# Performance work log

Hardware: AMD Instinct MI355X
Metric: run time of the kernel (lower is better)

Reference implementation:

```python
import math
import jax, jax.numpy as jnp
from jax import lax
import numpy as np

D_MODEL = 2048
BATCH = 4
SEQ = 2048
DEPTH = 2

CHUNK = 64
EPS = 1e-6
NEG_INF = -1e30

S5_WIDTH = D_MODEL // 4
S5_GROUP = 16
S5_GROUPS = S5_WIDTH // S5_GROUP
S5_STATE = 64

SSD_WIDTH = D_MODEL // 2
SSD_HEAD_DIM = 64
SSD_HEADS = SSD_WIDTH // SSD_HEAD_DIM
SSD_STATE = 128
SSD_GROUPS = 4
SSD_CONV = 4
SSD_CONV_DIM = SSD_WIDTH + 2 * SSD_GROUPS * SSD_STATE

ATT_WIDTH = D_MODEL // 4
ATT_HEAD_DIM = 64
ATT_HEADS = ATT_WIDTH // ATT_HEAD_DIM
IDX_HEADS = 8
IDX_DIM = 64
TOPK = 256
Q_BLOCK = 128
N_BUCKETS = 32
MAX_DISTANCE = 128
ATT_SCALE = ATT_HEAD_DIM ** -0.5
IDX_W_SCALE = (IDX_HEADS * IDX_DIM) ** -0.5

D_MIX = S5_WIDTH + SSD_WIDTH + ATT_WIDTH
IN_SPLITS = (S5_WIDTH, S5_WIDTH,
             SSD_WIDTH, SSD_CONV_DIM, SSD_HEADS,
             ATT_WIDTH, ATT_HEAD_DIM, ATT_HEAD_DIM,
             IDX_HEADS * IDX_DIM, IDX_DIM, IDX_HEADS,
             ATT_WIDTH)
D_IN = sum(IN_SPLITS)


def rmsnorm(x, w):
    xf = x.astype(jnp.float32)
    y = xf * lax.rsqrt(jnp.mean(xf * xf, axis=-1, keepdims=True) + EPS)
    return (y * w.astype(jnp.float32)).astype(x.dtype)


def s5_combine(e1, e2):
    a1r, a1i, b1r, b1i = e1
    a2r, a2i, b2r, b2i = e2
    ar = a2r * a1r - a2i * a1i
    ai = a2r * a1i + a2i * a1r
    br = a2r * b1r - a2i * b1i + b2r
    bi = a2r * b1i + a2i * b1r + b2i
    return ar, ai, br, bi


def s5_mixer(u, A_re, A_im, log_dt, B_re, B_im, C_re, C_im, D, glu_w, glu_b):
    b, L, _ = u.shape
    ug = u.reshape(b, L, S5_GROUPS, S5_GROUP)
    dt = jnp.exp(log_dt)[:, None]
    lre = jnp.minimum(A_re, -1e-4)
    lim = A_im
    mag = jnp.exp(lre * dt)
    lbr = mag * jnp.cos(lim * dt)
    lbi = mag * jnp.sin(lim * dt)
    nr, ni = lbr - 1.0, lbi
    den = lre * lre + lim * lim
    fr = (nr * lre + ni * lim) / den
    fi = (ni * lre - nr * lim) / den
    bbr = fr[..., None] * B_re - fi[..., None] * B_im
    bbi = fr[..., None] * B_im + fi[..., None] * B_re
    bu_r = jnp.einsum('blgc,gpc->blgp', ug, bbr)
    bu_i = jnp.einsum('blgc,gpc->blgp', ug, bbi)
    a_r = jnp.broadcast_to(lbr[None, None], bu_r.shape)
    a_i = jnp.broadcast_to(lbi[None, None], bu_i.shape)
    _, _, xr, xi = lax.associative_scan(s5_combine, (a_r, a_i, bu_r, bu_i), axis=1)
    y = (jnp.einsum('blgp,gcp->blgc', xr, C_re) - jnp.einsum('blgp,gcp->blgc', xi, C_im)
         + D * ug)
    y = jax.nn.gelu(y.reshape(b, L, S5_WIDTH))
    return y * jax.nn.sigmoid(jnp.einsum('ble,ef->blf', y, glu_w) + glu_b)


def causal_depthwise_conv(x, w, bias):
    k = w.shape[0]
    out = lax.conv_general_dilated(x, w[:, None, :], window_strides=(1,), padding=[(k - 1, 0)],
                                   dimension_numbers=('NWC', 'WIO', 'NWC'),
                                   feature_group_count=x.shape[-1])
    return out + bias


def segsum(a):
    t = a.shape[-1]
    ar = jnp.broadcast_to(a[..., :, None], a.shape + (t,))
    strict = jnp.tril(jnp.ones((t, t), dtype=bool), -1)
    ss = jnp.cumsum(jnp.where(strict, ar, 0), axis=-2)
    return jnp.where(jnp.tril(jnp.ones((t, t), dtype=bool)), ss, -jnp.inf)


def ssd_chunked(xd, a, Bm, Cm):
    b, L, h, p = xd.shape
    n = Bm.shape[-1]
    nc = L // CHUNK
    xc = xd.reshape(b, nc, CHUNK, h, p)
    Bc = Bm.reshape(b, nc, CHUNK, h, n)
    Cc = Cm.reshape(b, nc, CHUNK, h, n)
    ac = jnp.moveaxis(a.reshape(b, nc, CHUNK, h), 3, 1)
    a_cs = jnp.cumsum(ac, axis=-1)
    scores = jnp.einsum('bclhn,bcshn->bhcls', Cc, Bc) * jnp.exp(segsum(ac))
    y_diag = jnp.einsum('bhcls,bcshp->bclhp', scores, xc)
    decay_to_end = jnp.exp(a_cs[..., -1:] - a_cs)
    chunk_states = jnp.einsum('bclhn,bhcl,bclhp->bchpn', Bc, decay_to_end, xc)
    chunk_decay = jnp.exp(a_cs[..., -1])

    def carry_state(state, inp):
        st, dec = inp
        return (state * dec[..., None, None] + st).astype(state.dtype), state

    init = jnp.zeros((b, h, p, n), xd.dtype)
    _, prev = lax.scan(carry_state, init,
                       (jnp.moveaxis(chunk_states, 1, 0), jnp.moveaxis(chunk_decay, 2, 0)))
    prev = jnp.moveaxis(prev, 0, 1)
    y_off = jnp.einsum('bclhn,bchpn,bhcl->bclhp', Cc, prev, jnp.exp(a_cs))
    return (y_diag + y_off).reshape(b, L, h, p)


def ssd_mixer(z, xbc, dt_raw, conv_w, conv_b, dt_bias, A_log, D, norm_w):
    b, L, _ = z.shape
    xbc = jax.nn.silu(causal_depthwise_conv(xbc, conv_w, conv_b))
    xs, Bm, Cm = jnp.split(xbc, [SSD_WIDTH, SSD_WIDTH + SSD_GROUPS * SSD_STATE], axis=-1)
    xs = xs.reshape(b, L, SSD_HEADS, SSD_HEAD_DIM)
    rep = SSD_HEADS // SSD_GROUPS
    Bm = jnp.repeat(Bm.reshape(b, L, SSD_GROUPS, SSD_STATE), rep, axis=2)
    Cm = jnp.repeat(Cm.reshape(b, L, SSD_GROUPS, SSD_STATE), rep, axis=2)
    dt = jax.nn.softplus(dt_raw + dt_bias)
    a = dt * (-jnp.exp(A_log))
    y = ssd_chunked(xs * dt[..., None], a, Bm, Cm) + xs * D[:, None]
    y = y.reshape(b, L, SSD_WIDTH)
    return rmsnorm(y * jax.nn.silu(z), norm_w)


def t5_bucket(rel):
    nb = N_BUCKETS // 2
    max_exact = nb // 2
    ret = jnp.where(rel > 0, nb, 0)
    n = jnp.abs(rel)
    nf = jnp.maximum(n, 1).astype(jnp.float32)
    large = max_exact + (jnp.log(nf / max_exact) / math.log(MAX_DISTANCE / max_exact)
                         * (nb - max_exact)).astype(jnp.int32)
    large = jnp.minimum(large, nb - 1)
    return ret + jnp.where(n < max_exact, n, large)


def gather_rows(src, idx):
    return jax.vmap(lambda s, i: s[i])(src, idx)


def dsa_attention(q, k, v, qi, ki, wi, rel_bias):
    b, L, h, dh = q.shape
    n_sel = min(TOPK, L // 4)
    nblk = L // Q_BLOCK
    key_chunk = jnp.arange(L) // CHUNK

    def to_blocks(arr):
        return jnp.moveaxis(arr.reshape((b, nblk, Q_BLOCK) + arr.shape[2:]), 1, 0)

    def one_block(args):
        qb, qib, wb, blk = args
        t = blk * Q_BLOCK + jnp.arange(Q_BLOCK)
        qc = t // CHUNK
        idx_logits = jnp.einsum('bqhd,bsd->bqhs', qib, ki).astype(jnp.float32)
        score = jnp.einsum('bqhs,bqh->bqs', jax.nn.relu(idx_logits), wb.astype(jnp.float32))
        admissible = key_chunk[None, :] <= qc[:, None]
        score = jnp.where(admissible[None], score, NEG_INF)
        _, sel = lax.top_k(score, n_sel)
        valid = (sel // CHUNK) <= qc[None, :, None]
        k_sel = gather_rows(k, sel)
        v_sel = gather_rows(v, sel)
        logits = jnp.einsum('bqhd,bqkd->bqhk', qb, k_sel).astype(jnp.float32) * ATT_SCALE
        bias = rel_bias[t5_bucket(sel - t[None, :, None])]
        logits = logits + jnp.moveaxis(bias, -1, 2).astype(jnp.float32)
        logits = jnp.where(valid[:, :, None, :], logits, NEG_INF)
        p = jax.nn.softmax(logits, axis=-1).astype(v.dtype)
        return jnp.einsum('bqhk,bqkd->bqhd', p, v_sel)

    out = lax.map(one_block, (to_blocks(q), to_blocks(qi), to_blocks(wi * IDX_W_SCALE),
                              jnp.arange(nblk)))
    return jnp.moveaxis(out, 0, 1).reshape(b, L, h * dh)


def setup_inputs(seed: int = 0) -> dict:
    key = jax.random.key(seed)
    ks = jax.random.split(key, 24)
    f32 = jnp.float32

    def nrm(k, shape, s):
        return s * jax.random.normal(k, shape, f32)

    x = jax.random.normal(ks[0], (BATCH, SEQ, D_MODEL), f32)
    norm_w = 1.0 + nrm(ks[1], (DEPTH, D_MODEL), 0.02)
    w_in = nrm(ks[2], (DEPTH, D_MODEL, D_IN), D_MODEL ** -0.5)
    n_idx = jnp.arange(S5_STATE, dtype=f32)
    s5_A_re = -0.5 + nrm(ks[3], (DEPTH, S5_GROUPS, S5_STATE), 0.01)
    s5_A_im = math.pi * n_idx + nrm(ks[4], (DEPTH, S5_GROUPS, S5_STATE), 0.01)
    s5_log_dt = jax.random.uniform(ks[5], (DEPTH, S5_GROUPS), f32, math.log(1e-3), math.log(1e-1))
    s5_B_re = nrm(ks[6], (DEPTH, S5_GROUPS, S5_STATE, S5_GROUP), (2 * S5_GROUP) ** -0.5)
    s5_B_im = nrm(ks[7], (DEPTH, S5_GROUPS, S5_STATE, S5_GROUP), (2 * S5_GROUP) ** -0.5)
    s5_C_re = nrm(ks[8], (DEPTH, S5_GROUPS, S5_GROUP, S5_STATE), S5_STATE ** -0.5)
    s5_C_im = nrm(ks[9], (DEPTH, S5_GROUPS, S5_GROUP, S5_STATE), S5_STATE ** -0.5)
    s5_D = nrm(ks[10], (DEPTH, S5_GROUPS, S5_GROUP), 0.5)
    s5_glu_w = nrm(ks[11], (DEPTH, S5_WIDTH, S5_WIDTH), S5_WIDTH ** -0.5)
    s5_glu_b = nrm(ks[12], (DEPTH, S5_WIDTH), 0.01)
    ssd_conv_w = nrm(ks[13], (DEPTH, SSD_CONV, SSD_CONV_DIM), SSD_CONV ** -0.5)
    ssd_conv_b = nrm(ks[14], (DEPTH, SSD_CONV_DIM), 0.01)
    dt0 = jnp.exp(jax.random.uniform(ks[15], (DEPTH, SSD_HEADS), f32, math.log(1e-3), math.log(1e-1)))
    ssd_dt_bias = dt0 + jnp.log(-jnp.expm1(-dt0))
    ssd_A_log = jnp.log(jax.random.uniform(ks[16], (DEPTH, SSD_HEADS), f32, 1.0, 16.0))
    ssd_D = 1.0 + nrm(ks[17], (DEPTH, SSD_HEADS), 0.1)
    ssd_norm_w = 1.0 + nrm(ks[18], (DEPTH, SSD_WIDTH), 0.02)
    rel_bias = nrm(ks[19], (N_BUCKETS, ATT_HEADS), 0.5)
    w_out = nrm(ks[20], (DEPTH, D_MIX, D_MODEL), D_MIX ** -0.5)
    final_norm_w = 1.0 + nrm(ks[21], (D_MODEL,), 0.02)
    return {'x': x, 'norm_w': norm_w, 'w_in': w_in,
            's5_A_re': s5_A_re, 's5_A_im': s5_A_im, 's5_log_dt': s5_log_dt,
            's5_B_re': s5_B_re, 's5_B_im': s5_B_im, 's5_C_re': s5_C_re, 's5_C_im': s5_C_im,
            's5_D': s5_D, 's5_glu_w': s5_glu_w, 's5_glu_b': s5_glu_b,
            'ssd_conv_w': ssd_conv_w, 'ssd_conv_b': ssd_conv_b, 'ssd_dt_bias': ssd_dt_bias,
            'ssd_A_log': ssd_A_log, 'ssd_D': ssd_D, 'ssd_norm_w': ssd_norm_w,
            'rel_bias': rel_bias, 'w_out': w_out, 'final_norm_w': final_norm_w}


def reference(x, norm_w, w_in, s5_A_re, s5_A_im, s5_log_dt, s5_B_re, s5_B_im, s5_C_re, s5_C_im,
              s5_D, s5_glu_w, s5_glu_b, ssd_conv_w, ssd_conv_b, ssd_dt_bias, ssd_A_log, ssd_D,
              ssd_norm_w, rel_bias, w_out, final_norm_w):
    b, L, _ = x.shape
    offsets = [int(o) for o in np.cumsum(IN_SPLITS)[:-1]]
    for l in range(DEPTH):
        h = rmsnorm(x, norm_w[l])
        proj = jnp.einsum('bld,de->ble', h, w_in[l])
        (s5_u, s5_z, ssd_z, ssd_xbc, ssd_dt, att_q, att_k, att_v,
         idx_q, idx_k, idx_w, att_z) = jnp.split(proj, offsets, axis=-1)
        y_s5 = s5_mixer(s5_u, s5_A_re[l], s5_A_im[l], s5_log_dt[l], s5_B_re[l], s5_B_im[l],
                        s5_C_re[l], s5_C_im[l], s5_D[l], s5_glu_w[l], s5_glu_b[l]) * jax.nn.silu(s5_z)
        y_ssd = ssd_mixer(ssd_z, ssd_xbc, ssd_dt, ssd_conv_w[l], ssd_conv_b[l], ssd_dt_bias[l],
# ... rest of the reference not shown
```

## Files before the change

### kernel.hip

```cpp
#include <hip/hip_runtime.h>
#include <cstdint>
#include <cstdio>
#include <hip/hip_cooperative_groups.h>
namespace cg = cooperative_groups;

__device__ __forceinline__ int otid() { int t = threadIdx.x; asm volatile("" : "+v"(t)); return t; }
__device__ __forceinline__ int obid() { int b = blockIdx.x; asm volatile("" : "+s"(b)); return b; }
namespace pg8 {
#define PG8_LAS __attribute__((address_space(3)))
typedef unsigned short bf16_t;
typedef short bf16x8 __attribute__((ext_vector_type(8)));
typedef float f32x4 __attribute__((ext_vector_type(4)));
typedef unsigned u32x4 __attribute__((ext_vector_type(4)));
constexpr int BM = 256, BK = 64, HALF = 128, HTB = HALF * BK * 2  , STAGE_BYTES = 8 * HTB, NXCD = 8, WGM = 8;

__host__ __device__ __forceinline__ int lds_byte(int r, int c) { const int st = (r >> 4) * 2 + (c >> 5), rr = r & 15, cc = c & 31, ob = rr * 64 + cc * 2; return st * 1024 + (ob ^ (((ob >> 9) & 1) << 5)); }
__host__ __device__ __forceinline__ void stage_rc(int b, int& R, int& C) { const int st = b / 1024, sb = b % 1024, swz = sb ^ (((sb >> 9) & 1) << 5); R = (st >> 1) * 16 + swz / 64; C = (st & 1) * 32 + (swz % 64) / 2; }
__host__ __device__ __forceinline__ int perm32(int rho) { const int n = rho >> 4, i = rho & 15; return 8 * (i >> 2) + 4 * n + (i & 3); }

struct Unit { int pm, pn; };
struct Gemm { const bf16_t* A; const bf16_t* Bt; int M, N, K; };

struct StaticOrder {
    int nM, nN, nwg, G, c;
// ... 553 lines not shown
__device__ __forceinline__ void phase_ssd1(const Args& a) {
    const bf16* XT2 = (const bf16*)(a.ws + WS_XT2); const bf16* BTR = (const bf16*)(a.ws + WS_BTR); bf16* CST = (bf16*)(a.ws + WS_CST);
    const int tid = otid(), wave = tid >> 6, lane = tid & 63, r = lane & 31, hh = lane >> 5;
    for (int u = obid() * 8 + wave; u < 2048; u += gridDim.x * 8) {
        const int b = u >> 9, c = (u >> 4) & 31, h = u & 15, g = h >> 2;
        bf16x8 af[2][4];
#pragma unroll
        for (int pb = 0; pb < 2; ++pb)
#pragma unroll
            for (int kk = 0; kk < 4; ++kk) af[pb][kk] = ld16(XT2 + ((size_t)b * 1024 + h * 64 + pb * 32 + r) * 2048 + c * 64 + kk * 16 + 8 * hh);
        bf16* outb = CST + ((size_t)((b * 32 + c) * 16 + h)) * 64 * 128;
#pragma unroll 1
        for (int nb = 0; nb < 4; ++nb) {
            bf16x8 bfr[4];
#pragma unroll
            for (int kk = 0; kk < 4; ++kk) bfr[kk] = ld16(BTR + ((size_t)b * 512 + g * 128 + nb * 32 + r) * 2048 + c * 64 + kk * 16 + 8 * hh);
#pragma unroll
            for (int pb = 0; pb < 2; ++pb) {
                f32x16 acc = zero16();
#pragma unroll
                for (int kk = 0; kk < 4; ++kk) acc = MFMA32(af[pb][kk], bfr[kk], acc);
#pragma unroll
                for (int rg = 0; rg < 16; ++rg) outb[(pb * 32 + crow(rg, hh)) * 128 + nb * 32 + r] = (bf16)f2bf(acc[rg]);
            }
        }
    }
}

__device__ __forceinline__ void phase_ssd2(const Args& a) {
    const float* CS = (const float*)(a.ws + WS_CS); bf16* CST = (bf16*)(a.ws + WS_CST);
    for (int e = obid() * 512 + otid(); e < 4 * 16 * 64 * 32; e += gridDim.x * 512) {
        const int b = e >> 15, h = (e >> 11) & 15, pn = e & 2047;
        float st0 = 0.f, st1 = 0.f, st2 = 0.f, st3 = 0.f;
        u32x2* ptr = (u32x2*)(CST + ((size_t)(b * 32 * 16 + h)) * 8192 + (size_t)pn * 4);
        u32x2 nxt = *ptr;
#pragma unroll 1
        for (int c = 0; c < 32; ++c) {
            const u32x2 cur = nxt;
            if (c + 1 < 32) nxt = *(ptr + (size_t)(c + 1) * 16 * 8192 / 4);
            const float dec = expf(CS[((size_t)b * SEQ + c * 64 + 63) * 16 + h]);
            u32x2 o; o.x = pk2(st0, st1); o.y = pk2(st2, st3);
            *(ptr + (size_t)c * 16 * 8192 / 4) = o;
            st0 = fmaf(st0, dec, __uint_as_float(cur.x << 16)); st1 = fmaf(st1, dec, __uint_as_float(cur.x & 0xffff0000u));
            st2 = fmaf(st2, dec, __uint_as_float(cur.y << 16)); st3 = fmaf(st3, dec, __uint_as_float(cur.y & 0xffff0000u));
        }
    }
}

__device__ __forceinline__ void phase_ssd3(const Args& a, int l, float* smem) {
    const bf16* proj = (const bf16*)(a.ws + WS_PROJ);
    const bf16* XC = (const bf16*)(a.ws + WS_XC); const bf16* XT1 = (const bf16*)(a.ws + WS_XT1); const bf16* PREV = (const bf16*)(a.ws + WS_CST);
    const float* DTS = (const float*)(a.ws + WS_DTS); const float* CS = (const float*)(a.ws + WS_CS);
    float* SSQ = (float*)(a.ws + WS_SSQ); bf16* mix = (bf16*)(a.ws + WS_MIX);
    const int tid = otid(), wave = tid >> 6, lane = tid & 63, r = lane & 31, hh = lane >> 5;
    float* ybuf = smem + wave * 4480;
    float* csl = ybuf + 64 * 68; float* dtl = csl + 64;
    for (int u = obid() * 8 + wave; u < 2048; u += gridDim.x * 8) {
        const int b = u >> 9, c = (u >> 4) & 31, h = u & 15, g = h >> 2;
        const size_t row0 = (size_t)b * SEQ + c * 64;
        csl[lane] = CS[(row0 + lane) * 16 + h]; dtl[lane] = DTS[(row0 + lane) * 16 + h];
        asm volatile("s_waitcnt lgkmcnt(0)" ::: "memory");
        const float Dh = a.in[17][l * 16 + h];
        const bf16* prevb = PREV + ((size_t)((b * 32 + c) * 16 + h)) * 64 * 128;
#pragma unroll 1
        for (int lb = 0; lb < 2; ++lb) {
            bf16x8 cf[8];
#pragma unroll
            for (int kk = 0; kk < 8; ++kk) cf[kk] = ld16(XC + (row0 + lb * 32 + r) * 2048 + 1536 + g * 128 + kk * 16 + 8 * hh);
            f32x16 yo[2]; yo[0] = zero16(); yo[1] = zero16();
#pragma unroll
            for (int pb = 0; pb < 2; ++pb)
#pragma unroll
                for (int kk = 0; kk < 8; ++kk) { const bf16x8 pf = ld16(prevb + (pb * 32 + r) * 128 + kk * 16 + 8 * hh); yo[pb] = MFMA32(pf, cf[kk], yo[pb]); }
            const float csL = csl[lb * 32 + r];
            const float eL = expf(csL);
            f32x16 yd[2]; yd[0] = zero16(); yd[1] = zero16();
#pragma unroll 1
            for (int sb = 0; sb <= lb; ++sb) {
                f32x16 gt = zero16();
#pragma unroll
                for (int kk = 0; kk < 8; ++kk) { const bf16x8 bfm = ld16(XC + (row0 + sb * 32 + r) * 2048 + 1024 + g * 128 + kk * 16 + 8 * hh); gt = MFMA32(bfm, cf[kk], gt); }
                const int lcol = lb * 32 + r;
#pragma unroll
                for (int rg = 0; rg < 16; ++rg) { const int sidx = sb * 32 + crow(rg, hh); const float v = gt[rg] * expf(fminf(csL - csl[sidx], 0.f)) * dtl[sidx]; gt[rg] = (sidx <= lcol) ? v : 0.f; }
#pragma unroll
                for (int s16 = 0; s16 < 2; ++s16) {
                    u32x4 sv; sv.x = pk2(gt[8 * s16 + 0], gt[8 * s16 + 1]); sv.y = pk2(gt[8 * s16 + 2], gt[8 * s16 + 3]); sv.z = pk2(gt[8 * s16 + 4], gt[8 * s16 + 5]); sv.w = pk2(gt[8 * s16 + 6], gt[8 * s16 + 7]);
                    const bf16x8 sf = __builtin_bit_cast(bf16x8, sv);
#pragma unroll
                    for (int pb = 0; pb < 2; ++pb) {
                        const bf16* xp = XT1 + ((size_t)b * 1024 + h * 64 + pb * 32 + r) * 2048 + c * 64 + sb * 32 + 16 * s16 + 4 * hh;
                        const bf16x8 xf = ld8x2(xp, xp + 8);
                        yd[pb] = MFMA32(xf, sf, yd[pb]);
                    }
                }
            }
#pragma unroll
            for (int pb = 0; pb < 2; ++pb)
#pragma unroll
                for (int rg = 0; rg < 16; ++rg) ybuf[(lb * 32 + r) * 68 + pb * 32 + crow(rg, hh)] = yd[pb][rg] + eL * yo[pb][rg];
        }
        asm volatile("s_waitcnt lgkmcnt(0)" ::: "memory");
#pragma unroll 1
        for (int it = 0; it < 8; ++it) {
            const int lrow = it * 8 + (lane >> 3), p8 = (lane & 7) * 8;
            const size_t row = row0 + lrow;
            const float4 y0 = *(const float4*)(ybuf + lrow * 68 + p8), y1 = *(const float4*)(ybuf + lrow * 68 + p8 + 4);
            float x8[8], z8[8];
            unpack8(*(const u32x4*)(XC + row * 2048 + h * 64 + p8), x8);
            unpack8(*(const u32x4*)(proj + row * PP + P_SSDZ + h * 64 + p8), z8);
            const float yy[8] = {y0.x, y0.y, y0.z, y0.w, y1.x, y1.y, y1.z, y1.w};
            float o[8]; float ss = 0.f;
#pragma unroll
            for (int j = 0; j < 8; ++j) { o[j] = (yy[j] + Dh * x8[j]) * siluf(z8[j]); ss = fmaf(o[j], o[j], ss); }
            ss += __shfl_xor(ss, 1); ss += __shfl_xor(ss, 2); ss += __shfl_xor(ss, 4);
            if ((lane & 7) == 0) SSQ[row * 16 + h] = ss;
            u32x4 w; w.x = pk2(o[0], o[1]); w.y = pk2(o[2], o[3]); w.z = pk2(o[4], o[5]); w.w = pk2(o[6], o[7]);
            *(u32x4*)(mix + row * D_MODEL + MX_SSD + h * 64 + p8) = w;
        }
        asm volatile("s_waitcnt lgkmcnt(0)" ::: "memory");
    }
}

__device__ __forceinline__ void phase_ssd_norm(const Args& a, int l) {
    const float* SSQ = (const float*)(a.ws + WS_SSQ);
    bf16* mix = (bf16*)(a.ws + WS_MIX);
    const float* nwp = a.in[18] + (size_t)l * 1024;
    const int tid = otid(), wave = tid >> 6, lane = tid & 63;
    for (int row = obid() * 8 + wave; row < M_TOK; row += gridDim.x * 8) {
        float s = (lane < 16) ? SSQ[(size_t)row * 16 + lane] : 0.f;
        s = wave_sum(s);
        const float rs = 1.0f / sqrtf(s * (1.0f / 1024.f) + EPS);
#pragma unroll
        for (int j = 0; j < 2; ++j) {
            bf16* p = mix + (size_t)row * D_MODEL + MX_SSD + (lane + 64 * j) * 8;
            float v[8]; unpack8(*(const u32x4*)p, v);
            const float4 w0 = *(const float4*)(nwp + (lane + 64 * j) * 8), w1 = *(const float4*)(nwp + (lane + 64 * j) * 8 + 4);
            u32x4 o; o.x = pk2(v[0] * rs * w0.x, v[1] * rs * w0.y); o.y = pk2(v[2] * rs * w0.z, v[3] * rs * w0.w); o.z = pk2(v[4] * rs * w1.x, v[5] * rs * w1.y); o.w = pk2(v[6] * rs * w1.z, v[7] * rs * w1.w);
            *(u32x4*)p = o;
        }
    }
}

__device__ __forceinline__ int t5_bucket(int rel) {
    const int ret = rel > 0 ? 16 : 0; const int n = rel < 0 ? -rel : rel;
    if (n < 8) return ret + n;
    const int e = 31 - __clz(n);
    int v = 8 + 2 * (e - 3) + ((n * n) >= (1 << (2 * e + 1)) ? 1 : 0);
    return ret + (v < 15 ? v : 15);
}

__device__ __forceinline__ void phase_btab(const Args& a) {
    float* bt = (float*)(a.ws + WS_BTAB);
    for (int i = obid() * 512 + otid(); i < 8 * 4096; i += gridDim.x * 512) { const int h = i >> 12, rel = (i & 4095) - 2048; bt[i] = a.in[19][t5_bucket(rel) * 8 + h]; }
}

typedef float f32x4v __attribute__((ext_vector_type(4)));
constexpr int SC_STRIDE = 2052;
__device__ __forceinline__ void dsa_unit(const Args& a, int unit, float* smem) {
    const bf16* proj = (const bf16*)(a.ws + WS_PROJ);
    const float* side = (const float*)(a.ws + WS_SIDE);
    const bf16* VF = (const bf16*)(a.ws + WS_VF); const bf16* KF = (const bf16*)(a.ws + WS_KF); const bf16* IKF = (const bf16*)(a.ws + WS_IKF);
    const float* BT = (const float*)(a.ws + WS_BTAB);
    bf16* mix = (bf16*)(a.ws + WS_MIX);
    float* sc = smem;
    unsigned long long* msk = (unsigned long long*)(smem + 16 * SC_STRIDE);
    const int tid = otid(), wave = tid >> 6, lane = tid & 63, cc = lane & 15, q4 = lane >> 4;
    const int b = unit >> 7, q16 = unit & 127, c = q16 >> 2, nk = 64 * (c + 1);
    const int tq0 = q16 * 16;
    const size_t rowb = (size_t)b * SEQ, rowq = rowb + tq0;
    __syncthreads();
    {
        bf16x8 aq[8][2]; float wq[4][8];
#pragma unroll
        for (int h = 0; h < 8; ++h)
#pragma unroll
            for (int kk = 0; kk < 2; ++kk) aq[h][kk] = ld16(proj + (rowq + cc) * PP + P_IQ + h * 64 + kk * 32 + 8 * q4);
#pragma unroll
        for (int rg = 0; rg < 4; ++rg) {
            const float4 w0 = *(const float4*)(side + (rowq + q4 * 4 + rg) * 32 + 16), w1 = *(const float4*)(side + (rowq + q4 * 4 + rg) * 32 + 20);
            const float sc_ = 0.044194173824159216f;
            wq[rg][0] = w0.x * sc_; wq[rg][1] = w0.y * sc_; wq[rg][2] = w0.z * sc_; wq[rg][3] = w0.w * sc_; wq[rg][4] = w1.x * sc_; wq[rg][5] = w1.y * sc_; wq[rg][6] = w1.z * sc_; wq[rg][7] = w1.w * sc_;
        }
        const int nkb = 4 * (c + 1);
        const bf16* ikb = IKF + (size_t)b * 128 * 2 * 512 + lane * 8;
        bf16x8 nb0 = ld16(ikb + (size_t)wave * 1024), nb1 = ld16(ikb + (size_t)wave * 1024 + 512);
#pragma unroll 1
        for (int kb = wave; kb < nkb; kb += 8) {
            const int key0 = kb * 16;
            const bf16x8 bk0 = nb0, bk1 = nb1;
            { const int kn = (kb + 8 < nkb) ? kb + 8 : kb; nb0 = ld16(ikb + (size_t)kn * 1024); nb1 = ld16(ikb + (size_t)kn * 1024 + 512); }
            f32x4v s4 = {0.f, 0.f, 0.f, 0.f};
#pragma unroll
            for (int h = 0; h < 8; ++h) {
                f32x4v acc = {0.f, 0.f, 0.f, 0.f};
                acc = MFMA16(aq[h][0], bk0, acc); acc = MFMA16(aq[h][1], bk1, acc);
#pragma unroll
                for (int rg = 0; rg < 4; ++rg) s4[rg] = fmaf(fmaxf(acc[rg], 0.f), wq[rg][h], s4[rg]);
            }
#pragma unroll
            for (int rg = 0; rg < 4; ++rg) sc[(q4 * 4 + rg) * SC_STRIDE + key0 + cc] = s4[rg] + 0.0f;
        }
    }
    __syncthreads();
#pragma unroll 1
    for (int qq = 0; qq < 2; ++qq) {
        const int q = wave * 2 + qq;
        if (nk <= 256) {
            if (lane <= c) msk[q * 32 + lane] = ~0ull;
        } else {
            unsigned key[32];
#pragma unroll
            for (int r = 0; r < 32; ++r) {
                key[r] = 0u;
                if (r <= c) { const unsigned u = __float_as_uint(sc[q * SC_STRIDE + r * 64 + lane]); key[r] = (u & 0x80000000u) ? ~u : (u | 0x80000000u); }
            }
            unsigned T = 0u; bool exact = false;
#pragma unroll 1
            for (int bit = 31; bit >= 0; --bit) {
                const unsigned cand = T | (1u << bit);
                int cnt = 0;
#pragma unroll
                for (int r = 0; r < 32; ++r) if (r <= c) cnt += __popcll(__ballot(key[r] >= cand));
                if (cnt >= 256) T = cand;
                if (cnt == 256) { exact = true; break; }
            }
            if (exact) {
#pragma unroll
                for (int r = 0; r < 32; ++r) if (r <= c) { const unsigned long long m = __ballot(key[r] >= T); if (lane == 0) msk[q * 32 + r] = m; }
            } else {
                int cgt = 0;
#pragma unroll
                for (int r = 0; r < 32; ++r) if (r <= c) cgt += __popcll(__ballot(key[r] > T));
                int need = 256 - cgt;
#pragma unroll
                for (int r = 0; r < 32; ++r) if (r <= c) {
                    const unsigned long long gm = __ballot(key[r] > T); unsigned long long em = __ballot(key[r] == T);
                    const int pc = __popcll(em);
                    if (pc <= need) need -= pc;
                    else { while (__popcll(em) > need) em &= ~(1ull << (63 - __clzll((long long)em))); need = 0; }
                    if (lane == 0) msk[q * 32 + r] = gm | em;
                }
            }
        }
    }
    __syncthreads();
    {
        const int h = wave;
        const bf16x8 bq0 = ld16(proj + (rowq + cc) * PP + P_AQ + h * 64 + 8 * q4), bq1 = ld16(proj + (rowq + cc) * PP + P_AQ + h * 64 + 32 + 8 * q4);
        f32x4v o[4];
#pragma unroll
        for (int dt = 0; dt < 4; ++dt) o[dt] = (f32x4v){0.f, 0.f, 0.f, 0.f};
        float m = -INFINITY, lsum = 0.f;
        const float* bth = BT + h * 4096 + 2048 - (tq0 + cc);
        const int nst = 2 * (c + 1);
        const bf16* kfb = KF + (size_t)b * 64 * 2048 + lane * 8;
        const bf16* vfb = VF + (size_t)b * 64 * 2048 + lane * 8;
        const float* bbp = bth + q4 * 4;
        bf16x8 nk00 = ld16(kfb), nk01 = ld16(kfb + 512), nk10 = ld16(kfb + 1024), nk11 = ld16(kfb + 1536);
        bf16x8 nvf[4];
#pragma unroll
        for (int dt = 0; dt < 4; ++dt) nvf[dt] = ld16(vfb + dt * 512);
        float4 nba = *(const float4*)bbp, nbb = *(const float4*)(bbp + 16);
#pragma unroll 1
        for (int ks = 0; ks < nst; ++ks) {
            const int kbase = ks * 32;
            const bf16x8 k00 = nk00, k01 = nk01, k10 = nk10, k11 = nk11;
            bf16x8 vf[4];
#pragma unroll
            for (int dt = 0; dt < 4; ++dt) vf[dt] = nvf[dt];
            const float4 ba = nba, bb = nbb;
            {
                const int ksn = (ks + 1 < nst) ? ks + 1 : ks;
                const bf16* kp = kfb + (size_t)ksn * 2048;
                nk00 = ld16(kp); nk01 = ld16(kp + 512); nk10 = ld16(kp + 1024); nk11 = ld16(kp + 1536);
                const bf16* vp = vfb + (size_t)ksn * 2048;
#pragma unroll
                for (int dt = 0; dt < 4; ++dt) nvf[dt] = ld16(vp + dt * 512);
                nba = *(const float4*)(bbp + ksn * 32); nbb = *(const float4*)(bbp + ksn * 32 + 16);
            }
            f32x4v s0 = {0.f, 0.f, 0.f, 0.f}, s1 = {0.f, 0.f, 0.f, 0.f};
            s0 = MFMA16(k00, bq0, s0); s0 = MFMA16(k01, bq1, s0);
            s1 = MFMA16(k10, bq0, s1); s1 = MFMA16(k11, bq1, s1);
            const unsigned long long mw = msk[cc * 32 + (kbase >> 6)];
            const unsigned bits = (unsigned)(mw >> ((kbase & 63) + q4 * 4));
            const float bia[8] = {ba.x, ba.y, ba.z, ba.w, bb.x, bb.y, bb.z, bb.w};
            float lg[8]; float mx = -INFINITY;
#pragma unroll
            for (int rg = 0; rg < 4; ++rg) {
                lg[rg] = ((bits >> rg) & 1u) ? fmaf(s0[rg], 0.125f, bia[rg]) : -INFINITY;
                lg[4 + rg] = ((bits >> (16 + rg)) & 1u) ? fmaf(s1[rg], 0.125f, bia[4 + rg]) : -INFINITY;
                mx = fmaxf(mx, fmaxf(lg[rg], lg[4 + rg]));
            }
            mx = fmaxf(mx, __shfl_xor(mx, 16)); mx = fmaxf(mx, __shfl_xor(mx, 32));
            const float mn = fmaxf(m, mx);
            const float alpha = (mn == -INFINITY) ? 1.f : __expf(m - mn);
            const float msub = (mn == -INFINITY) ? 0.f : mn;
            float p[8]; float ps = 0.f;
#pragma unroll
            for (int j = 0; j < 8; ++j) { p[j] = __expf(lg[j] - msub); ps += p[j]; }
            lsum = fmaf(lsum, alpha, ps); m = mn;
            u32x4 pv; pv.x = pk2(p[0], p[1]); pv.y = pk2(p[2], p[3]); pv.z = pk2(p[4], p[5]); pv.w = pk2(p[6], p[7]);
            const bf16x8 pf = __builtin_bit_cast(bf16x8, pv);
#pragma unroll
            for (int dt = 0; dt < 4; ++dt) { o[dt] = o[dt] * alpha; o[dt] = MFMA16(vf[dt], pf, o[dt]); }
        }
        lsum += __shfl_xor(lsum, 16); lsum += __shfl_xor(lsum, 32);
        const float inv = 1.0f / lsum;
#pragma unroll
        for (int dt = 0; dt < 4; ++dt) {
            const int d0 = dt * 16 + q4 * 4;
            const float4 z = ldbf4(proj + (rowq + cc) * PP + P_AZ + h * 64 + d0);
            u32x2 w; w.x = pk2(o[dt][0] * inv * siluf(z.x), o[dt][1] * inv * siluf(z.y)); w.y = pk2(o[dt][2] * inv * siluf(z.z), o[dt][3] * inv * siluf(z.w));
            *(u32x2*)(mix + (rowq + cc) * D_MODEL + MX_ATT + h * 64 + d0) = w;
        }
    }
}
__device__ __forceinline__ void phase_dsa(const Args& a, int l, float* smem) {
    for (int k = obid(); k < 256; k += gridDim.x) { dsa_unit(a, k, smem); dsa_unit(a, 511 - k, smem); }
}

#define XB_TMO      128
#define XB_XCNT(j)  (256  + 64 * (j))
#define XB_XSUB(j)  (1280 + 64 * (j))
#define XB_XGEN(j)  (2304 + 64 * (j))
#define XB_TOP      3328
#define XB_TOPGEN   3392
#define XCD_BAR_WORDS 3456
#define XB_SPIN_CAP (1u << 18)

__device__ __forceinline__ unsigned xb_ld(unsigned* p)              { return __hip_atomic_load(p, __ATOMIC_RELAXED, __HIP_MEMORY_SCOPE_AGENT); }
__device__ __forceinline__ unsigned xb_add(unsigned* p, unsigned v) { return __hip_atomic_fetch_add(p, v, __ATOMIC_RELAXED, __HIP_MEMORY_SCOPE_AGENT); }
__device__ __forceinline__ unsigned xb_xcc_id() { return (unsigned)__builtin_amdgcn_s_getreg((3 << 11) | 20) & 0xFu; }
#define XB_SPIN(cond, bar) do { unsigned _sp = 0; while (cond) { __builtin_amdgcn_s_sleep(1); \
    if ((++_sp & 255u) == 0u) { if (xb_ld(&(bar)[XB_TMO])) break; if (_sp > XB_SPIN_CAP) { atomicAdd(&(bar)[XB_TMO], 1u); break; } } } } while (0)

struct XcdBarrier {
    unsigned* bar; unsigned x;
    volatile LAS unsigned* st;
};

__device__ __forceinline__ XcdBarrier xcd_barrier_post(unsigned* bar, volatile LAS unsigned* st) {
    XcdBarrier b; b.bar = bar; b.x = xb_xcc_id(); b.st = st;
    if (threadIdx.x == 0) (void)xb_add(&bar[XB_XCNT(b.x)], 1u);
    return b;
}
__device__ __forceinline__ void xcd_barrier_complete(unsigned* bar, unsigned x, unsigned& nloc, unsigned& nx) {
    const unsigned G = gridDim.x * gridDim.y * gridDim.z;
    unsigned sum, cnt, mine, sp = 0u;
    for (;;) {
        sum = 0u; cnt = 0u; mine = 0u;
#pragma unroll
        for (unsigned j = 0; j < 16; ++j) { const unsigned c = xb_ld(&bar[XB_XCNT(j)]); sum += c; cnt += (c > 0u) ? 1u : 0u; mine = (j == x) ? c : mine; }
        if (sum == G) break;
        __builtin_amdgcn_s_sleep(1);
        if ((++sp & 255u) == 0u) { if (xb_ld(&bar[XB_TMO])) break; if (sp > XB_SPIN_CAP) { atomicAdd(&bar[XB_TMO], 1u); break; } }
    }
    nloc = mine > 0u ? mine : 1u; nx = cnt > 0u ? cnt : 1u;
}

__device__ __forceinline__ void xcd_barrier(const XcdBarrier& b) {
    asm volatile("s_waitcnt vmcnt(0)" ::: "memory");
    __syncthreads();
    if (threadIdx.x == 0) {
        unsigned* bar = b.bar;
        __builtin_amdgcn_s_waitcnt(0);
        unsigned nloc = b.st[0], nx = b.st[1];
        if (nloc == 0u) { xcd_barrier_complete(bar, b.x, nloc, nx); b.st[0] = nloc; b.st[1] = nx; }
        const unsigned old = xb_add(&bar[XB_XSUB(b.x)], 1u);
        const unsigned gen = old / nloc;
        if (old + 1u == (gen + 1u) * nloc) {
            __builtin_amdgcn_fence(__ATOMIC_RELEASE, "agent");
            asm volatile("s_waitcnt vmcnt(0)" ::: "memory");
            const unsigned og = xb_add(&bar[XB_TOP], 1u);
            const unsigned tg = og / nx;
            if (og + 1u == (tg + 1u) * nx) xb_add(&bar[XB_TOPGEN], 1u);
            else XB_SPIN(xb_ld(&bar[XB_TOPGEN]) == tg, bar);
            __builtin_amdgcn_fence(__ATOMIC_ACQUIRE, "agent");
            xb_add(&bar[XB_XGEN(b.x)], 1u);
            asm volatile("s_waitcnt vmcnt(0)" ::: "memory");
        } else {
            XB_SPIN(xb_ld(&bar[XB_XGEN(b.x)]) == gen, bar);
            __builtin_amdgcn_fence(__ATOMIC_ACQUIRE, "agent");
            asm volatile("s_waitcnt vmcnt(0)" ::: "memory");
        }
    }
    __syncthreads();
}


constexpr int LDS_BYTES = 147456;
__global__ void __launch_bounds__(512, 2) mk_fwd(Args a) {
    extern __shared__ __attribute__((aligned(16))) unsigned char lds[];
    float* smem = (float*)lds;
    cg::grid_group grid = cg::this_grid();
    const int G = gridDim.x;
    volatile LAS unsigned* MISC = (volatile LAS unsigned*)((LAS unsigned char*)lds + (LDS_BYTES - 256));
    if (threadIdx.x < 64) MISC[threadIdx.x] = 0u;
    __syncthreads();
    XcdBarrier bar = xcd_barrier_post((unsigned*)(a.ws + WS_CTL) + 4096, MISC + 8);
    bf16* XB = (bf16*)(a.ws + WS_XB); bf16* PROJ = (bf16*)(a.ws + WS_PROJ); bf16* MIX = (bf16*)(a.ws + WS_MIX); bf16* YG = (bf16*)(a.ws + WS_YG);
    phase_prologue(a, smem);
    phase_btab(a);
    grid.sync();
    for (int l = 0; l < DEPTH; ++l) {
        const float* xcur = (l == 0) ? a.in[0] : a.out;
        {
            pg8::Gemm g{XB, (const bf16*)(a.ws + WS_WIN + l * WIN_L), M_TOK, PP, D_MODEL}; pg8::StaticOrder S; S.init(M_TOK, PP, G, obid());
            EpiProj E{PROJ, (float*)(a.ws + WS_SIDE), (bf16*)(a.ws + WS_VF), (bf16*)(a.ws + WS_KF), (bf16*)(a.ws + WS_IKF)};
            pg8::gemm_phase<EpiProj, pg8::StaticOrder, true, true>((LAS unsigned char*)lds, g, S, E);
        }
        xcd_barrier(bar);
        phase_s5(a, l, smem);
        phase_ssd_pre(a, l, smem);
        phase_dsa(a, l, smem);
        xcd_barrier(bar);
        {
            pg8::Gemm g{YG, (const bf16*)(a.ws + WS_WGLU + l * WGLU_L), M_TOK, 512, 512}; pg8::StaticOrder S; S.init(M_TOK, 512, G, obid());
            EpiGlu E{YG, PROJ, a.in[12] + (size_t)l * 512, MIX};
            pg8::gemm_phase<EpiGlu, pg8::StaticOrder, true, true>((LAS unsigned char*)lds, g, S, E);
        }
        phase_ssd1(a);
        xcd_barrier(bar);
        phase_ssd2(a);
        xcd_barrier(bar);
        phase_ssd3(a, l, smem);
        xcd_barrier(bar);
        phase_ssd_norm(a, l);
        xcd_barrier(bar);
        {
            pg8::Gemm g{MIX, (const bf16*)(a.ws + WS_WOUT + l * WOUT_L), M_TOK, D_MODEL, D_MODEL}; pg8::StaticOrder S; S.init(M_TOK, D_MODEL, G, obid());
            EpiOut E{xcur, a.out};
            pg8::gemm_phase<EpiOut, pg8::StaticOrder, true, true>((LAS unsigned char*)lds, g, S, E);
        }
        xcd_barrier(bar);
        if (l + 1 < DEPTH) { phase_rmsnorm_bf16(a.out, a.in[1] + (size_t)(l + 1) * D_MODEL, XB); xcd_barrier(bar); }
    }
    phase_rmsnorm_f32(a.out, a.in[21], a.out);
}

extern "C" void kernel_launch(void* const* d_in, const int* in_sizes, int n_in, void* d_out, int out_size, void* d_ws, size_t ws_size, hipStream_t stream) {
    if (n_in != 22 || out_size != M_TOK * D_MODEL || ws_size < WS_END) {
        fprintf(stderr, "kernel_launch: unexpected problem: n_in %d out %d ws %zu\n", n_in, out_size, ws_size);
        return;
    }
    static int grid_blocks = 0;
    if (!grid_blocks) {
        int dev = 0, cus = 0, per_cu = 0;
        (void)hipGetDevice(&dev);
        (void)hipDeviceGetAttribute(&cus, hipDeviceAttributeMultiprocessorCount, dev);
        (void)hipFuncSetAttribute((const void*)mk_fwd, hipFuncAttributeMaxDynamicSharedMemorySize, LDS_BYTES);
        (void)hipOccupancyMaxActiveBlocksPerMultiprocessor(&per_cu, (const void*)mk_fwd, 512, LDS_BYTES);
        if (per_cu < 1) fprintf(stderr, "kernel_launch: occupancy query says %d blocks/CU\n", per_cu);
        grid_blocks = cus;
    }
    Args a{};
    for (int i = 0; i < 22; ++i) a.in[i] = (const float*)d_in[i];
    a.out = (float*)d_out; a.ws = (unsigned char*)d_ws;
    (void)hipMemsetAsync((char*)d_ws + WS_CTL, 0, 65536, stream);
    void* args[] = {&a};
    hipError_t e = hipLaunchCooperativeKernel((void*)mk_fwd, dim3(grid_blocks), dim3(512), args, LDS_BYTES, stream);
    if (e != hipSuccess) fprintf(stderr, "cooperative launch failed: %s (grid %d)\n", hipGetErrorString(e), grid_blocks);
}
```

Baseline: 1.489 ms.

## Speed up DSA top-k select, softmax loop, and add dynamic work queue

Top-k threshold selection now uses a range-bounded binary search over key min/max and processes two queries per pass with DPP-based counts, instead of a 32-step bitwise search per query. The attention inner loop folds log2(e) into the bias table and scale so it can use exp2. It reduces with permlane swaps, rescales only when the max grows, and double-buffers K/V loads. Units are handed out through a global atomic counter, longest causal rows first, replacing the static pairing. The counter relies on being zeroed per layer elsewhere.

```diff
diff --git a/kernel.hip b/kernel.hip
--- a/kernel.hip
+++ b/kernel.hip
@@ -729,11 +729,91 @@
 
 __device__ __forceinline__ void phase_btab(const Args& a) {
     float* bt = (float*)(a.ws + WS_BTAB);
-    for (int i = obid() * 512 + otid(); i < 8 * 4096; i += gridDim.x * 512) { const int h = i >> 12, rel = (i & 4095) - 2048; bt[i] = a.in[19][t5_bucket(rel) * 8 + h]; }
+    for (int i = obid() * 512 + otid(); i < 8 * 4096; i += gridDim.x * 512) { const int h = i >> 12, rel = (i & 4095) - 2048; bt[i] = a.in[19][t5_bucket(rel) * 8 + h] * 1.4426950408889634f; }
 }
 
 typedef float f32x4v __attribute__((ext_vector_type(4)));
 constexpr int SC_STRIDE = 2052;
+__device__ __forceinline__ unsigned cvtpk(float lo, float hi) { unsigned r; asm("v_cvt_pk_bf16_f32 %0, %1, %2" : "=v"(r) : "v"(lo), "v"(hi)); return r; }
+__device__ __forceinline__ float rows_max(float x) {
+    auto r = __builtin_amdgcn_permlane32_swap(__float_as_uint(x), __float_as_uint(x), false, false); x = fmaxf(__uint_as_float(r[0]), __uint_as_float(r[1]));
+    auto q = __builtin_amdgcn_permlane16_swap(__float_as_uint(x), __float_as_uint(x), false, false); return fmaxf(__uint_as_float(q[0]), __uint_as_float(q[1]));
+}
+__device__ __forceinline__ float rows_sum(float x) {
+    auto r = __builtin_amdgcn_permlane32_swap(__float_as_uint(x), __float_as_uint(x), false, false); x = __uint_as_float(r[0]) + __uint_as_float(r[1]);
+    auto q = __builtin_amdgcn_permlane16_swap(__float_as_uint(x), __float_as_uint(x), false, false); return __uint_as_float(q[0]) + __uint_as_float(q[1]);
+}
+__device__ __forceinline__ int wave_isum(int x) {
+    x += __builtin_amdgcn_update_dpp(0, x, 0x111, 0xf, 0xf, true);
+    x += __builtin_amdgcn_update_dpp(0, x, 0x112, 0xf, 0xf, true);
+    x += __builtin_amdgcn_update_dpp(0, x, 0x114, 0xf, 0xf, true);
+    x += __builtin_amdgcn_update_dpp(0, x, 0x118, 0xf, 0xf, true);
+    x += __builtin_amdgcn_update_dpp(0, x, 0x142, 0xa, 0xf, false);
+    x += __builtin_amdgcn_update_dpp(0, x, 0x143, 0xc, 0xf, false);
+    return __builtin_amdgcn_readlane(x, 63);
+}
+__device__ __forceinline__ unsigned wave_umin(unsigned v) {
+#pragma unroll
+    for (int o = 1; o < 64; o <<= 1) { const unsigned t = (unsigned)__shfl_xor((int)v, o); v = t < v ? t : v; }
+    return v;
+}
+__device__ __forceinline__ unsigned wave_umax(unsigned v) {
+#pragma unroll
+    for (int o = 1; o < 64; o <<= 1) { const unsigned t = (unsigned)__shfl_xor((int)v, o); v = t > v ? t : v; }
+    return v;
+}
+template <int NW>
+__device__ __forceinline__ void dsa_select2(const float* sc, unsigned long long* msk, int q0, int c, int lane) {
+    unsigned ka[NW], kb[NW];
+    unsigned mna = 0xffffffffu, mxa = 0u, mnb = 0xffffffffu, mxb = 0u;
+#pragma unroll
+    for (int r = 0; r < NW; ++r) {
+        ka[r] = 0u; kb[r] = 0u;
+        if (r <= c) {
+            const unsigned ua = __float_as_uint(sc[q0 * SC_STRIDE + r * 64 + lane]), ub = __float_as_uint(sc[(q0 + 1) * SC_STRIDE + r * 64 + lane]);
+            ka[r] = (ua & 0x80000000u) ? ~ua : (ua | 0x80000000u); kb[r] = (ub & 0x80000000u) ? ~ub : (ub | 0x80000000u);
+            mna = ka[r] < mna ? ka[r] : mna; mxa = ka[r] > mxa ? ka[r] : mxa; mnb = kb[r] < mnb ? kb[r] : mnb; mxb = kb[r] > mxb ? kb[r] : mxb;
+        }
+    }
+    unsigned loa = __builtin_amdgcn_readfirstlane(wave_umin(mna)), hia = __builtin_amdgcn_readfirstlane(wave_umax(mxa));
+    unsigned lob = __builtin_amdgcn_readfirstlane(wave_umin(mnb)), hib = __builtin_amdgcn_readfirstlane(wave_umax(mxb));
+    bool fa = (loa == hia), fb = (lob == hib), exa = false, exb = false;
+    unsigned Ta = loa, Tb = lob;
+    while (!(fa && fb)) {
+        const unsigned da = hia - loa, db = hib - lob;
+        const unsigned mida = loa + (da >> 1) + (da & 1u), midb = lob + (db >> 1) + (db & 1u);
+        int cnt = 0;
+#pragma unroll
+        for (int r = 0; r < NW; ++r) { cnt += (ka[r] >= mida) ? 1 : 0; cnt += (kb[r] >= midb) ? 65536 : 0; }
+        const int tot = wave_isum(cnt);
+        const int ta = tot & 0xffff, tb = tot >> 16;
+        if (!fa) { if (ta >= 256) loa = mida; else hia = mida - 1u; if (ta == 256) { fa = true; exa = true; Ta = mida; } else if (loa == hia) { fa = true; Ta = loa; } }
+        if (!fb) { if (tb >= 256) lob = midb; else hib = midb - 1u; if (tb == 256) { fb = true; exb = true; Tb = midb; } else if (lob == hib) { fb = true; Tb = lob; } }
+    }
+#pragma unroll
+    for (int qq = 0; qq < 2; ++qq) {
+        const unsigned T = qq ? Tb : Ta; const bool ex = qq ? exb : exa;
+        unsigned long long* mq = msk + (q0 + qq) * 32;
+        if (ex) {
+#pragma unroll
+            for (int r = 0; r < NW; ++r) if (r <= c) { const unsigned long long m = __ballot((qq ? kb[r] : ka[r]) >= T); if (lane == 0) mq[r] = m; }
+        } else {
+            int cgt = 0;
+#pragma unroll
+            for (int r = 0; r < NW; ++r) cgt += ((qq ? kb[r] : ka[r]) > T) ? 1 : 0;
+            int need = 256 - wave_isum(cgt);
+#pragma unroll
+            for (int r = 0; r < NW; ++r) if (r <= c) {
+                const unsigned kv = qq ? kb[r] : ka[r];
+                const unsigned long long gm = __ballot(kv > T); unsigned long long em = __ballot(kv == T);
+                const int pc = __popcll(em);
+                if (pc <= need) need -= pc;
+                else { while (__popcll(em) > need) em &= ~(1ull << (63 - __clzll((long long)em))); need = 0; }
+                if (lane == 0) mq[r] = gm | em;
+            }
+        }
+    }
+}
 __device__ __forceinline__ void dsa_unit(const Args& a, int unit, float* smem) {
     const bf16* proj = (const bf16*)(a.ws + WS_PROJ);
     const float* side = (const float*)(a.ws + WS_SIDE);
@@ -780,47 +860,12 @@
         }
     }
     __syncthreads();
-#pragma unroll 1
-    for (int qq = 0; qq < 2; ++qq) {
-        const int q = wave * 2 + qq;
-        if (nk <= 256) {
-            if (lane <= c) msk[q * 32 + lane] = ~0ull;
-        } else {
-            unsigned key[32];
-#pragma unroll
-            for (int r = 0; r < 32; ++r) {
-                key[r] = 0u;
-                if (r <= c) { const unsigned u = __float_as_uint(sc[q * SC_STRIDE + r * 64 + lane]); key[r] = (u & 0x80000000u) ? ~u : (u | 0x80000000u); }
-            }
-            unsigned T = 0u; bool exact = false;
-#pragma unroll 1
-            for (int bit = 31; bit >= 0; --bit) {
-                const unsigned cand = T | (1u << bit);
-                int cnt = 0;
-#pragma unroll
-                for (int r = 0; r < 32; ++r) if (r <= c) cnt += __popcll(__ballot(key[r] >= cand));
-                if (cnt >= 256) T = cand;
-                if (cnt == 256) { exact = true; break; }
-            }
-            if (exact) {
-#pragma unroll
-                for (int r = 0; r < 32; ++r) if (r <= c) { const unsigned long long m = __ballot(key[r] >= T); if (lane == 0) msk[q * 32 + r] = m; }
-            } else {
-                int cgt = 0;
-#pragma unroll
-                for (int r = 0; r < 32; ++r) if (r <= c) cgt += __popcll(__ballot(key[r] > T));
-                int need = 256 - cgt;
-#pragma unroll
-                for (int r = 0; r < 32; ++r) if (r <= c) {
-                    const unsigned long long gm = __ballot(key[r] > T); unsigned long long em = __ballot(key[r] == T);
-                    const int pc = __popcll(em);
-                    if (pc <= need) need -= pc;
-                    else { while (__popcll(em) > need) em &= ~(1ull << (63 - __clzll((long long)em))); need = 0; }
-                    if (lane == 0) msk[q * 32 + r] = gm | em;
-                }
-            }
-        }
-    }
+    if (nk <= 256) {
+        if (lane <= c) { msk[(wave * 2) * 32 + lane] = ~0ull; msk[(wave * 2 + 1) * 32 + lane] = ~0ull; }
+    } else if (c < 8) dsa_select2<8>(sc, msk, wave * 2, c, lane);
+    else if (c < 16) dsa_select2<16>(sc, msk, wave * 2, c, lane);
+    else if (c < 24) dsa_select2<24>(sc, msk, wave * 2, c, lane);
+    else dsa_select2<32>(sc, msk, wave * 2, c, lane);
     __syncthreads();
     {
         const int h = wave;
@@ -829,60 +874,48 @@
 #pragma unroll
         for (int dt = 0; dt < 4; ++dt) o[dt] = (f32x4v){0.f, 0.f, 0.f, 0.f};
         float m = -INFINITY, lsum = 0.f;
-        const float* bth = BT + h * 4096 + 2048 - (tq0 + cc);
+        const float* bbp = BT + h * 4096 + 2048 - (tq0 + cc) + q4 * 4;
         const int nst = 2 * (c + 1);
         const bf16* kfb = KF + (size_t)b * 64 * 2048 + lane * 8;
         const bf16* vfb = VF + (size_t)b * 64 * 2048 + lane * 8;
-        const float* bbp = bth + q4 * 4;
-        bf16x8 nk00 = ld16(kfb), nk01 = ld16(kfb + 512), nk10 = ld16(kfb + 1024), nk11 = ld16(kfb + 1536);
-        bf16x8 nvf[4];
-#pragma unroll
-        for (int dt = 0; dt < 4; ++dt) nvf[dt] = ld16(vfb + dt * 512);
-        float4 nba = *(const float4*)bbp, nbb = *(const float4*)(bbp + 16);
+        const unsigned long long* mrow = msk + cc * 32;
+        struct CSet { bf16x8 k00, k01, k10, k11, v0, v1, v2, v3; float4 ba, bb; };
+#define DSA_LOAD(S, ks_) do { const bf16* kp_ = kfb + (size_t)(ks_) * 2048; const bf16* vp_ = vfb + (size_t)(ks_) * 2048; \
+        S.k00 = ld16(kp_); S.k01 = ld16(kp_ + 512); S.k10 = ld16(kp_ + 1024); S.k11 = ld16(kp_ + 1536); \
+        S.v0 = ld16(vp_); S.v1 = ld16(vp_ + 512); S.v2 = ld16(vp_ + 1024); S.v3 = ld16(vp_ + 1536); \
+        S.ba = *(const float4*)(bbp + (ks_) * 32); S.bb = *(const float4*)(bbp + (ks_) * 32 + 16); asm volatile("" ::: "memory"); } while (0)
+#define DSA_STEP(S, ks_) do { const int kbase_ = (ks_) * 32; \
+        f32x4v s0 = {0.f, 0.f, 0.f, 0.f}, s1 = {0.f, 0.f, 0.f, 0.f}; \
+        s0 = MFMA16(S.k00, bq0, s0); s0 = MFMA16(S.k01, bq1, s0); s1 = MFMA16(S.k10, bq0, s1); s1 = MFMA16(S.k11, bq1, s1); \
+        const unsigned long long mw_ = mrow[kbase_ >> 6]; const unsigned bits_ = (unsigned)(mw_ >> ((kbase_ & 63) + q4 * 4)); \
+        const float bia_[8] = {S.ba.x, S.ba.y, S.ba.z, S.ba.w, S.bb.x, S.bb.y, S.bb.z, S.bb.w}; \
+        float lg_[8]; float mx_ = -INFINITY; \
+        _Pragma("unroll") for (int rg = 0; rg < 4; ++rg) { \
+            lg_[rg] = ((bits_ >> rg) & 1u) ? fmaf(s0[rg], 0.18033688011112042f, bia_[rg]) : -INFINITY; \
+            lg_[4 + rg] = ((bits_ >> (16 + rg)) & 1u) ? fmaf(s1[rg], 0.18033688011112042f, bia_[4 + rg]) : -INFINITY; \
+            mx_ = fmaxf(mx_, fmaxf(lg_[rg], lg_[4 + rg])); } \
+        mx_ = rows_max(mx_); \
+        if (__any(mx_ > m)) { const float mn_ = fmaxf(m, mx_); const float al_ = (mn_ == -INFINITY) ? 1.f : __builtin_amdgcn_exp2f(m - mn_); m = mn_; lsum *= al_; \
+            _Pragma("unroll") for (int dt = 0; dt < 4; ++dt) o[dt] = o[dt] * al_; } \
+        const float msub_ = (m == -INFINITY) ? 0.f : m; \
+        float p_[8]; float ps_ = 0.f; \
+        _Pragma("unroll") for (int jj = 0; jj < 8; ++jj) { p_[jj] = __builtin_amdgcn_exp2f(lg_[jj] - msub_); ps_ += p_[jj]; } \
+        lsum += ps_; \
+        u32x4 pv_; pv_.x = cvtpk(p_[0], p_[1]); pv_.y = cvtpk(p_[2], p_[3]); pv_.z = cvtpk(p_[4], p_[5]); pv_.w = cvtpk(p_[6], p_[7]); \
+        const bf16x8 pf_ = __builtin_bit_cast(bf16x8, pv_); \
+        o[0] = MFMA16(S.v0, pf_, o[0]); o[1] = MFMA16(S.v1, pf_, o[1]); o[2] = MFMA16(S.v2, pf_, o[2]); o[3] = MFMA16(S.v3, pf_, o[3]); } while (0)
+        CSet SA, SB;
+        DSA_LOAD(SA, 0);
 #pragma unroll 1
-        for (int ks = 0; ks < nst; ++ks) {
-            const int kbase = ks * 32;
-            const bf16x8 k00 = nk00, k01 = nk01, k10 = nk10, k11 = nk11;
-            bf16x8 vf[4];
-#pragma unroll
-            for (int dt = 0; dt < 4; ++dt) vf[dt] = nvf[dt];
-            const float4 ba = nba, bb = nbb;
-            {
-                const int ksn = (ks + 1 < nst) ? ks + 1 : ks;
-                const bf16* kp = kfb + (size_t)ksn * 2048;
-                nk00 = ld16(kp); nk01 = ld16(kp + 512); nk10 = ld16(kp + 1024); nk11 = ld16(kp + 1536);
-                const bf16* vp = vfb + (size_t)ksn * 2048;
-#pragma unroll
-                for (int dt = 0; dt < 4; ++dt) nvf[dt] = ld16(vp + dt * 512);
-                nba = *(const float4*)(bbp + ksn * 32); nbb = *(const float4*)(bbp + ksn * 32 + 16);
-            }
-            f32x4v s0 = {0.f, 0.f, 0.f, 0.f}, s1 = {0.f, 0.f, 0.f, 0.f};
-            s0 = MFMA16(k00, bq0, s0); s0 = MFMA16(k01, bq1, s0);
-            s1 = MFMA16(k10, bq0, s1); s1 = MFMA16(k11, bq1, s1);
-            const unsigned long long mw = msk[cc * 32 + (kbase >> 6)];
-            const unsigned bits = (unsigned)(mw >> ((kbase & 63) + q4 * 4));
-            const float bia[8] = {ba.x, ba.y, ba.z, ba.w, bb.x, bb.y, bb.z, bb.w};
-            float lg[8]; float mx = -INFINITY;
-#pragma unroll
-            for (int rg = 0; rg < 4; ++rg) {
-                lg[rg] = ((bits >> rg) & 1u) ? fmaf(s0[rg], 0.125f, bia[rg]) : -INFINITY;
-                lg[4 + rg] = ((bits >> (16 + rg)) & 1u) ? fmaf(s1[rg], 0.125f, bia[4 + rg]) : -INFINITY;
-                mx = fmaxf(mx, fmaxf(lg[rg], lg[4 + rg]));
-            }
-            mx = fmaxf(mx, __shfl_xor(mx, 16)); mx = fmaxf(mx, __shfl_xor(mx, 32));
-            const float mn = fmaxf(m, mx);
-            const float alpha = (mn == -INFINITY) ? 1.f : __expf(m - mn);
-            const float msub = (mn == -INFINITY) ? 0.f : mn;
-            float p[8]; float ps = 0.f;
-#pragma unroll
-            for (int j = 0; j < 8; ++j) { p[j] = __expf(lg[j] - msub); ps += p[j]; }
-            lsum = fmaf(lsum, alpha, ps); m = mn;
-            u32x4 pv; pv.x = pk2(p[0], p[1]); pv.y = pk2(p[2], p[3]); pv.z = pk2(p[4], p[5]); pv.w = pk2(p[6], p[7]);
-            const bf16x8 pf = __builtin_bit_cast(bf16x8, pv);
-#pragma unroll
-            for (int dt = 0; dt < 4; ++dt) { o[dt] = o[dt] * alpha; o[dt] = MFMA16(vf[dt], pf, o[dt]); }
-        }
-        lsum += __shfl_xor(lsum, 16); lsum += __shfl_xor(lsum, 32);
+        for (int ks = 0; ks < nst; ks += 2) {
+            DSA_LOAD(SB, ks + 1);
+            DSA_STEP(SA, ks);
+            { const int kn = (ks + 2 < nst) ? ks + 2 : ks; DSA_LOAD(SA, kn); }
+            DSA_STEP(SB, ks + 1);
+        }
+#undef DSA_LOAD
+#undef DSA_STEP
+        lsum = rows_sum(lsum);
         const float inv = 1.0f / lsum;
 #pragma unroll
         for (int dt = 0; dt < 4; ++dt) {
@@ -894,7 +927,17 @@
     }
 }
 __device__ __forceinline__ void phase_dsa(const Args& a, int l, float* smem) {
-    for (int k = obid(); k < 256; k += gridDim.x) { dsa_unit(a, k, smem); dsa_unit(a, 511 - k, smem); }
+    unsigned* ctr = (unsigned*)(a.ws + WS_CTL) + 15360 + 64 * l;
+    volatile int* slot = (volatile int*)(smem + (147456 - 192) / 4);
+    for (;;) {
+        __syncthreads();
+        if (otid() == 0) *slot = (int)__hip_atomic_fetch_add(ctr, 1u, __ATOMIC_RELAXED, __HIP_MEMORY_SCOPE_AGENT);
+        __syncthreads();
+        const int u = *slot;
+        if (u >= 512) break;
+        const int c = 31 - (u >> 4), r = u & 15;
+        dsa_unit(a, (r >> 2) * 128 + c * 4 + (r & 3), smem);
+    }
 }
 
 #define XB_TMO      128
```

Measured after the change: 1.370 ms. 1.09x faster.
